# Performance work log

Measured on AMD Instinct MI355X. Metric: run time of the kernel, lower is better.

## Reference

```python
"""Hybrid decoder trunk: 4 pre-RMSNorm residual layers (YOCO-style dual path).

Layers 0..N_A-1 : chunked causal gMLP spatial-gating token mixer + causal ConvFFN.
After layer N_A-1: one shared K/V/forget-gate side computed from the residual stream.
Layers N_A..DEPTH-1 : forgetting attention (FoX) reading the shared K/V/forget-gate
                     cumulative sums, own query/output-gate projections, + ConvFFN.
Final RMSNorm.

Input  x: (BATCH, SEQ, D_MODEL) float32
Output  : (BATCH, SEQ, D_MODEL)
"""
import jax, jax.numpy as jnp
from jax import lax

D_MODEL = 2048
BATCH = 4
SEQ = 4096
DEPTH = 4

N_A = DEPTH // 2
N_B = DEPTH - N_A

CHUNK = 128
A_WIDTH = D_MODEL
A_GROUPS = 16
A_GROUP_DIM = A_WIDTH // A_GROUPS

N_HEADS = 16
HEAD_DIM = 128
ATT_WIDTH = N_HEADS * HEAD_DIM
Q_BLOCK = 128

FFN_DIM = 5632
CONV_W = 3

EPS = 1e-6


def rmsnorm(x, g):
    xf = x.astype(jnp.float32)
    r = lax.rsqrt(jnp.mean(xf * xf, axis=-1, keepdims=True) + EPS)
    return (xf * r).astype(x.dtype) * g


def chunked_gmlp(xn, w_in, v_norm, w_s, b_s, w_out):
    """u * (W_s v + b) with W_s a per-group causal (lower-triangular) CHUNK x CHUNK matrix."""
    B, S, _ = xn.shape
    z = jax.nn.gelu(xn @ w_in, approximate=False)
    u, v = jnp.split(z, 2, axis=-1)
    v = rmsnorm(v, v_norm)
    v = v.reshape(B, S // CHUNK, CHUNK, A_GROUPS, A_GROUP_DIM)
    causal = jnp.tril(jnp.ones((CHUNK, CHUNK), dtype=bool))
    w = jnp.where(causal[None], w_s, jnp.zeros_like(w_s))
    mixed = jnp.einsum('gts,bnsgc->bntgc', w, v) + b_s.T[:, :, None]
    gated = u * mixed.reshape(B, S, A_WIDTH)
    return gated @ w_out


def conv_ffn(xn, w_up, conv_w, conv_b, w_down):
    """up-projection -> causal depthwise conv (width 3) -> SiLU gate * value -> down."""
    S = xn.shape[1]
    h = xn @ w_up
    hp = jnp.pad(h, ((0, 0), (CONV_W - 1, 0), (0, 0)))
    h = sum(hp[:, k:k + S] * conv_w[k] for k in range(CONV_W)) + conv_b
    gate, val = jnp.split(h, 2, axis=-1)
    return (jax.nn.silu(gate) * val) @ w_down


def fox_shared_kv(h, kv_norm, w_kvf, b_f, k_norm):
    """Shared key side: keys (QK-normed), values, cumulative log forget gates."""
    B, S, _ = h.shape
    xn = rmsnorm(h, kv_norm)
    kvf = xn @ w_kvf
    k = kvf[..., :ATT_WIDTH].reshape(B, S, N_HEADS, HEAD_DIM)
    v = kvf[..., ATT_WIDTH:2 * ATT_WIDTH].reshape(B, S, N_HEADS, HEAD_DIM)
    f = kvf[..., 2 * ATT_WIDTH:] + b_f
    k = rmsnorm(k, k_norm).transpose(0, 2, 1, 3)
    v = v.transpose(0, 2, 1, 3)
    log_f = jax.nn.log_sigmoid(f.astype(jnp.float32))
    c = jnp.cumsum(log_f, axis=1).transpose(0, 2, 1)
    return k, v, c


def forgetting_attention(xn, w_qg, q_norm, w_out, k, v, c):
    """softmax(q.k/sqrt(d) + c[t] - c[s]) over s <= t, swept in 128-query blocks."""
    B, S, _ = xn.shape
    qg = xn @ w_qg
    q, g = jnp.split(qg, 2, axis=-1)
    q = rmsnorm(q.reshape(B, S, N_HEADS, HEAD_DIM), q_norm).transpose(0, 2, 1, 3)
    scale = HEAD_DIM ** -0.5
    outs = []
    for i in range(S // Q_BLOCK):
        lo, hi = i * Q_BLOCK, (i + 1) * Q_BLOCK
        qb = q[:, :, lo:hi]
        kb = k[:, :, :hi]
        vb = v[:, :, :hi]
        s = (jnp.einsum('bhqd,bhkd->bhqk', qb, kb).astype(jnp.float32) * scale
             + c[:, :, lo:hi, None] - c[:, :, None, :hi])
        mask = (lo + jnp.arange(Q_BLOCK))[:, None] >= jnp.arange(hi)[None, :]
        s = jnp.where(mask, s, -jnp.inf)
        p = jax.nn.softmax(s, axis=-1).astype(vb.dtype)
        outs.append(jnp.einsum('bhqk,bhkd->bhqd', p, vb))
    o = jnp.concatenate(outs, axis=2).transpose(0, 2, 1, 3).reshape(B, S, ATT_WIDTH)
    o = o * jax.nn.sigmoid(g)
    return o @ w_out


def setup_inputs(seed: int = 0) -> dict:
    key = jax.random.key(seed)
    ks = jax.random.split(key, 24)
    f32 = jnp.float32

    def nrm(k, shape, scale):
        return jax.random.normal(k, shape, f32) * scale

    def gain(k, shape):
        return 1.0 + 0.02 * jax.random.normal(k, shape, f32)

    return {
        "x": jax.random.normal(ks[0], (BATCH, SEQ, D_MODEL), f32),
        "a_norm": gain(ks[1], (N_A, D_MODEL)),
        "a_w_in": nrm(ks[2], (N_A, D_MODEL, 2 * A_WIDTH), D_MODEL ** -0.5),
        "a_v_norm": gain(ks[3], (N_A, A_WIDTH)),
        "a_w_s": nrm(ks[4], (N_A, A_GROUPS, CHUNK, CHUNK), 0.5 * CHUNK ** -0.5),
        "a_b_s": 1.0 + 0.1 * jax.random.normal(ks[5], (N_A, A_GROUPS, CHUNK), f32),
        "a_w_out": nrm(ks[6], (N_A, A_WIDTH, D_MODEL), A_WIDTH ** -0.5),
        "kv_norm": gain(ks[7], (D_MODEL,)),
        "w_kvf": nrm(ks[8], (D_MODEL, 2 * ATT_WIDTH + N_HEADS), D_MODEL ** -0.5),
        "b_f": jax.random.uniform(ks[9], (N_HEADS,), f32, 2.0, 5.0),
        "k_norm": gain(ks[10], (HEAD_DIM,)),
        "b_norm": gain(ks[11], (N_B, D_MODEL)),
        "b_w_qg": nrm(ks[12], (N_B, D_MODEL, 2 * ATT_WIDTH), D_MODEL ** -0.5),
        "q_norm": gain(ks[13], (N_B, HEAD_DIM)),
        "b_w_out": nrm(ks[14], (N_B, ATT_WIDTH, D_MODEL), ATT_WIDTH ** -0.5),
        "f_norm": gain(ks[15], (DEPTH, D_MODEL)),
        "f_w_up": nrm(ks[16], (DEPTH, D_MODEL, 2 * FFN_DIM), D_MODEL ** -0.5),
        "f_conv_w": jnp.zeros((DEPTH, CONV_W, 2 * FFN_DIM), f32).at[:, CONV_W - 1].set(1.0)
                    + nrm(ks[17], (DEPTH, CONV_W, 2 * FFN_DIM), 0.3),
        "f_conv_b": nrm(ks[18], (DEPTH, 2 * FFN_DIM), 0.01),
        "f_w_down": nrm(ks[19], (DEPTH, FFN_DIM, D_MODEL), FFN_DIM ** -0.5),
        "final_norm": gain(ks[20], (D_MODEL,)),
    }


def reference(x, a_norm, a_w_in, a_v_norm, a_w_s, a_b_s, a_w_out,
              kv_norm, w_kvf, b_f, k_norm,
              b_norm, b_w_qg, q_norm, b_w_out,
              f_norm, f_w_up, f_conv_w, f_conv_b, f_w_down, final_norm):
    h = x
    k_sh = v_sh = c_sh = None
    for l in range(DEPTH):
        if l < N_A:
            h = h + chunked_gmlp(rmsnorm(h, a_norm[l]), a_w_in[l], a_v_norm[l],
                                 a_w_s[l], a_b_s[l], a_w_out[l])
        else:
            j = l - N_A
            h = h + forgetting_attention(rmsnorm(h, b_norm[j]), b_w_qg[j], q_norm[j],
                                         b_w_out[j], k_sh, v_sh, c_sh)
        h = h + conv_ffn(rmsnorm(h, f_norm[l]), f_w_up[l], f_conv_w[l],
                         f_conv_b[l], f_w_down[l])
        if l == N_A - 1:
            k_sh, v_sh, c_sh = fox_shared_kv(h, kv_norm, w_kvf, b_f, k_norm)
    return rmsnorm(h, final_norm)
```

## Files before the change

### kernel.hip

```cpp
#include <hip/hip_runtime.h>
#include <hip/hip_cooperative_groups.h>
#include <hip/hip_bf16.h>
#include <cstdio>
#include <cstdint>
namespace cg = cooperative_groups;
#ifndef PROBE
#define PROBE 0
#endif
__device__ __forceinline__ int opaque_tid() { int t = threadIdx.x; asm volatile("" : "+v"(t)); return t; }
namespace pg8 {
#define PG8_LAS __attribute__((address_space(3)))
typedef unsigned short bf16_t;
typedef short bf16x8 __attribute__((ext_vector_type(8)));
typedef float f32x4 __attribute__((ext_vector_type(4)));
typedef unsigned u32x4 __attribute__((ext_vector_type(4)));
constexpr int BM = 256, BK = 64, HALF = 128, HTB = HALF * BK * 2  , STAGE_BYTES = 8 * HTB, NXCD = 8, WGM = 8;

__host__ __device__ __forceinline__ int lds_byte(int r, int c) { const int st = (r >> 4) * 2 + (c >> 5), rr = r & 15, cc = c & 31, ob = rr * 64 + cc * 2; return st * 1024 + (ob ^ (((ob >> 9) & 1) << 5)); }
__host__ __device__ __forceinline__ void stage_rc(int b, int& R, int& C) { const int st = b / 1024, sb = b % 1024, swz = sb ^ (((sb >> 9) & 1) << 5); R = (st >> 1) * 16 + swz / 64; C = (st & 1) * 32 + (swz % 64) / 2; }
__host__ __device__ __forceinline__ int perm32(int rho) { const int n = rho >> 4, i = rho & 15; return 8 * (i >> 2) + 4 * n + (i & 3); }

struct Unit { int pm, pn; };
struct Gemm { const bf16_t* A; const bf16_t* Bt; int M, N, K; };

struct StaticOrder {
    int nM, nN, nwg, G, c;
    __host__ __device__ void init(int M, int N, int G_, int c_) { nM = M / BM; nN = N / BM; nwg = nM * nN; G = G_; c = c_; }
    __host__ __device__ bool next(int i, Unit& u) const {
        const long L = (long)i * G + c; if (L >= nwg) return false;
        int wgid = (int)L; { const int q = nwg / NXCD, r = nwg % NXCD, xcd = wgid % NXCD, off = wgid / NXCD; wgid = (xcd < r ? xcd * (q + 1) : r * (q + 1) + (xcd - r) * q) + off; }
        const int nig = WGM * nN, gid = wgid / nig, fm = gid * WGM, gsz = (nM - fm) < WGM ? (nM - fm) : WGM;
        u.pm = fm + ((wgid % nig) % gsz); u.pn = (wgid % nig) / gsz; return true;
    }
    __device__ __forceinline__ void a_ready(const Unit&) const {}
    __device__ __forceinline__ void done(const Unit&) const {}
};

__device__ __forceinline__ unsigned cvt_pk_bf16(float lo, float hi) { unsigned r; asm volatile("v_cvt_pk_bf16_f32 %0, %1, %2" : "=v"(r) : "v"(lo), "v"(hi)); return r; }
typedef float f32x2 __attribute__((ext_vector_type(2)));
__device__ __forceinline__ f32x2 gelu_pk(f32x2 v) {
    const f32x2 av = __builtin_elementwise_abs(v), d = av * 0.2316418882f + 1.0f;
    f32x2 t; t.x = __builtin_amdgcn_rcpf(d.x); t.y = __builtin_amdgcn_rcpf(d.y);
    f32x2 q = t * 0.5307027145f + (-0.7265760135f); q = q * t + 0.7107068705f; q = q * t + (-0.142248368f); q = q * t + 0.127414796f; q = q * t;
    const f32x2 s = (v * v) * (-0.72134752044f);
    f32x2 e; e.x = __builtin_amdgcn_exp2f(s.x); e.y = __builtin_amdgcn_exp2f(s.y);
    const f32x2 m = v * (q * e), r = v - m;
    f32x2 o; o.x = v.x < 0.f ? m.x : r.x; o.y = v.y < 0.f ? m.y : r.y; return o;
}
constexpr float RS_INV = 1.0f / 2048.0f, RS_EPS = 1e-6f;
template <int MODE, bool RSCALE> struct EpiBf {
    static constexpr bool PERM = true, AFTER_DRAIN = false;
    bf16_t* O; int ldc; int split_pn; float* ss; const float* rs;
    __device__ __forceinline__ void operator()(const f32x4 (&acc)[2][2][4][2], const Unit& u, int wr, int wc, int fr, int fq) const {
        const int row0 = u.pm * BM + wr * 64 + fr, col0 = u.pn * BM + wc * 32 + 8 * fq;
        const bool up = u.pn >= split_pn;
        float rr[2][4];
#pragma unroll
        for (int ai = 0; ai < 2; ++ai)
#pragma unroll
            for (int m = 0; m < 4; ++m) { rr[ai][m] = 1.f;
                if (RSCALE) { const f32x4* p = (const f32x4*)(rs + (size_t)(row0 + ai * HALF + m * 16) * 32 + fq * 8); const f32x4 a = p[0], b = p[1];
                    float t = ((a[0] + a[1]) + (a[2] + a[3])) + ((b[0] + b[1]) + (b[2] + b[3])); t += __shfl_xor(t, 16); t += __shfl_xor(t, 32); rr[ai][m] = 1.0f / sqrtf(t * RS_INV + RS_EPS); } }
#pragma unroll
        for (int ai = 0; ai < 2; ++ai)
#pragma unroll
            for (int m = 0; m < 4; ++m) { const int row = row0 + ai * HALF + m * 16; bf16_t* rowp = O + (size_t)row * ldc + col0; float s = 0.f;
#pragma unroll
                for (int bj = 0; bj < 2; ++bj) { f32x4 v0 = acc[ai][bj][m][0], v1 = acc[ai][bj][m][1];
                    if (RSCALE) { v0 = v0 * rr[ai][m]; v1 = v1 * rr[ai][m]; }
                    if (MODE == 1) { f32x2 a = gelu_pk((f32x2){v0[0], v0[1]}), b = gelu_pk((f32x2){v0[2], v0[3]}), c = gelu_pk((f32x2){v1[0], v1[1]}), d = gelu_pk((f32x2){v1[2], v1[3]});
                        v0 = (f32x4){a.x, a.y, b.x, b.y}; v1 = (f32x4){c.x, c.y, d.x, d.y};
                        s += (v0[0] * v0[0] + v0[1] * v0[1]) + (v0[2] * v0[2] + v0[3] * v0[3]) + (v1[0] * v1[0] + v1[1] * v1[1]) + (v1[2] * v1[2] + v1[3] * v1[3]); }
                    if (MODE == 2) { if (up) {
#pragma unroll
                        for (int e = 0; e < 4; ++e) { v0[e] = __builtin_amdgcn_rcpf(1.0f + __builtin_amdgcn_exp2f(-1.4426950408889634f * v0[e])); v1[e] = __builtin_amdgcn_rcpf(1.0f + __builtin_amdgcn_exp2f(-1.4426950408889634f * v1[e])); } } }
                    u32x4 w; w.x = cvt_pk_bf16(v0[0], v0[1]); w.y = cvt_pk_bf16(v0[2], v0[3]); w.z = cvt_pk_bf16(v1[0], v1[1]); w.w = cvt_pk_bf16(v1[2], v1[3]);
                    *(u32x4*)(rowp + bj * HALF) = w; }
                if (MODE == 1) { if (up) { s += __shfl_xor(s, 16); s += __shfl_xor(s, 32); if (fq == 0) ss[(size_t)row * 32 + (u.pn - split_pn) * 4 + wc] = s; } } }
    }
};
struct EpiRes {
    static constexpr bool PERM = true, AFTER_DRAIN = false;
    const float* base; float* out; bf16_t* hb; float* rss; int ldc;
    __device__ __forceinline__ void operator()(const f32x4 (&acc)[2][2][4][2], const Unit& u, int wr, int wc, int fr, int fq) const {
        const int row0 = u.pm * BM + wr * 64 + fr, col0 = u.pn * BM + wc * 32 + 8 * fq;
#pragma unroll
        for (int ai = 0; ai < 2; ++ai)
#pragma unroll
            for (int m = 0; m < 4; ++m) { const int row = row0 + ai * HALF + m * 16; const size_t off = (size_t)row * ldc + col0; f32x4 b[2][2]; float s = 0.f;
#pragma unroll
                for (int bj = 0; bj < 2; ++bj)
#pragma unroll
                    for (int n = 0; n < 2; ++n) b[bj][n] = *(const f32x4*)(base + off + bj * HALF + n * 4);
#pragma unroll
                for (int bj = 0; bj < 2; ++bj) { const f32x4 o0 = b[bj][0] + acc[ai][bj][m][0], o1 = b[bj][1] + acc[ai][bj][m][1];
                    *(f32x4*)(out + off + bj * HALF) = o0; *(f32x4*)(out + off + bj * HALF + 4) = o1;
                    u32x4 w; w.x = cvt_pk_bf16(o0[0], o0[1]); w.y = cvt_pk_bf16(o0[2], o0[3]); w.z = cvt_pk_bf16(o1[0], o1[1]); w.w = cvt_pk_bf16(o1[2], o1[3]);
                    *(u32x4*)(hb + off + bj * HALF) = w;
                    s += ((o0[0] * o0[0] + o0[1] * o0[1]) + (o0[2] * o0[2] + o0[3] * o0[3])) + ((o1[0] * o1[0] + o1[1] * o1[1]) + (o1[2] * o1[2] + o1[3] * o1[3])); }
                s += __shfl_xor(s, 16); s += __shfl_xor(s, 32); if (fq == 0) rss[(size_t)row * 32 + u.pn * 4 + wc] = s;
                if (m & 1) asm volatile("" ::: "memory"); }
    }
};
template <class Epi, class Sched, bool ALIGN_EPI = false, bool SP2 = false>
__device__ __forceinline__ void gemm_phase(PG8_LAS unsigned char* lds, const Gemm g, const Sched& S, const Epi& E) {
    const int tid = opaque_tid(), wid = __builtin_amdgcn_readfirstlane(tid >> 6), lane = tid & 63, wr = wid >> 2, wc = wid & 3, fr = lane & 15, fq = lane >> 4;
    const int K = g.K, nt = K / BK;
    unsigned voffA[2], voffB[2];
#pragma unroll
    for (int i = 0; i < 2; ++i) { int R, C; stage_rc(tid * 16 + i * 8192, R, C); const int Rb = Epi::PERM ? ((R & ~31) + perm32(R & 31)) : R;
        voffA[i] = (unsigned)(R * K + C) * 2u; voffB[i] = (unsigned)(Rb * K + C) * 2u; }
    const size_t kstep = (size_t)(BK * 2);
    const size_t hstep = (size_t)HALF * K * 2;
    const size_t tstep = 2 * hstep;
    const unsigned ldsw = (unsigned)wid * 1024u;
// ... 45 lines not shown
            const char* a1 = cA + (size_t)(t + 1) * kstep;
            const char* a2 = last ? nA : cA + (size_t)(t + 2) * kstep; const char* b2 = last ? nB : cB + (size_t)(t + 2) * kstep;
            const char* a3 = a2 + kstep; const char* b3 = b2 + kstep;
            if (last && has_next) S.a_ready(nxt);
            if constexpr (SP2) {
            PG8_LDB(B0, 0, 0); PG8_LDB(B1, 0, 1); PG8_SCHED; PG8_LDA(At, 0, 0); PG8_STAGE(PG8_SA(1, 1), a1 + hstep, voffA);
            PG8_WAIT_V(8); PG8_WAIT_L(0); PG8_BAR; PG8_MMA(0, 0, At, B0); PG8_MMA(0, 1, At, B1); PG8_BAR; PG8_SCHED;
            PG8_LDA(At, 0, 1); PG8_STAGE(PG8_SB(0, 0), b2, voffB); PG8_STAGE(PG8_SB(0, 1), b2 + hstep, voffB); PG8_STAGE(PG8_SA(0, 0), a2, voffA);
            PG8_WAIT_V(8); PG8_WAIT_L(0); PG8_BAR; PG8_MMA(1, 0, At, B0); PG8_MMA(1, 1, At, B1); PG8_BAR; PG8_SCHED;
            PG8_LDB(B0, 1, 0); PG8_LDB(B1, 1, 1); PG8_SCHED; PG8_LDA(At, 1, 0); PG8_STAGE(PG8_SA(0, 1), a2 + hstep, voffA);
            PG8_WAIT_V(8); PG8_WAIT_L(0); PG8_BAR; PG8_MMA(0, 0, At, B0); PG8_MMA(0, 1, At, B1); PG8_BAR; PG8_SCHED;
            PG8_LDA(At, 1, 1); PG8_STAGE(PG8_SB(1, 0), b3, voffB); PG8_STAGE(PG8_SB(1, 1), b3 + hstep, voffB); PG8_STAGE(PG8_SA(1, 0), a3, voffA);
            PG8_WAIT_V(8); PG8_WAIT_L(0); PG8_BAR; PG8_MMA(1, 0, At, B0); PG8_MMA(1, 1, At, B1); PG8_BAR; PG8_SCHED;
            } else {
            PG8_LDB(B0, 0, 0); PG8_SCHED; PG8_LDA(At, 0, 0); PG8_STAGE(PG8_SA(1, 1), a1 + hstep, voffA);
            PG8_WAIT_L(8); PG8_BAR; PG8_WAIT_L(0); PG8_MMA(0, 0, At, B0); PG8_BAR; PG8_SCHED;
            PG8_LDB(B1, 0, 1); PG8_STAGE(PG8_SB(0, 0), b2, voffB);
            PG8_BAR; PG8_WAIT_L(0); PG8_MMA(0, 1, At, B1); PG8_BAR;
            PG8_LDA(At, 0, 1); PG8_STAGE(PG8_SA(0, 0), a2, voffA);
            PG8_BAR; PG8_WAIT_L(0); PG8_MMA(1, 0, At, B0); PG8_BAR; PG8_SCHED;
            PG8_STAGE(PG8_SB(0, 1), b2 + hstep, voffB);
            PG8_WAIT_V(6); PG8_BAR; PG8_MMA(1, 1, At, B1); PG8_BAR;
            PG8_LDB(B0, 1, 0); PG8_SCHED; PG8_LDA(At, 1, 0); PG8_STAGE(PG8_SA(0, 1), a2 + hstep, voffA);
            PG8_WAIT_L(8); PG8_BAR; PG8_WAIT_L(0); PG8_MMA(0, 0, At, B0); PG8_BAR; PG8_SCHED;
            PG8_LDB(B1, 1, 1); PG8_STAGE(PG8_SB(1, 0), b3, voffB);
            PG8_BAR; PG8_WAIT_L(0); PG8_MMA(0, 1, At, B1); PG8_BAR;
            PG8_LDA(At, 1, 1); PG8_STAGE(PG8_SA(1, 0), a3, voffA);
            PG8_BAR; PG8_WAIT_L(0); PG8_MMA(1, 0, At, B0); PG8_BAR; PG8_SCHED;
            PG8_STAGE(PG8_SB(1, 1), b3 + hstep, voffB);
            PG8_WAIT_V(6); PG8_BAR; PG8_MMA(1, 1, At, B1); PG8_BAR;
            }
        }
        if constexpr (ALIGN_EPI) { if (wr == 0) PG8_BAR; }
        if constexpr (!Epi::AFTER_DRAIN) { E(acc, cur, wr, wc, fr, fq); S.done(cur); }
        if (!has_next) break;
#pragma unroll
        for (int a = 0; a < 2; ++a)
#pragma unroll
            for (int b = 0; b < 2; ++b)
#pragma unroll
                for (int m = 0; m < 4; ++m)
#pragma unroll
                    for (int n = 0; n < 2; ++n) acc[a][b][m][n] = (f32x4){0.f, 0.f, 0.f, 0.f};
        cur = nxt; cA = nA; cB = nB; ++ui;
        if constexpr (ALIGN_EPI) { if (wr == 1) PG8_BAR; }
    }
    PG8_WAIT_V(0);
    if constexpr (!ALIGN_EPI) { if (wr == 0) PG8_BAR; }
    PG8_BAR;
    if constexpr (Epi::AFTER_DRAIN) { E.fused(acc, cur, wr, wc, fr, fq, lds, wid, lane); S.done(cur); }
#undef PG8_SA
#undef PG8_SB
#undef PG8_STAGE
#undef PG8_LDA
#undef PG8_LDB
#undef PG8_MMA
#undef PG8_WAIT_V
#undef PG8_WAIT_L
#undef PG8_BAR
#undef PG8_SCHED
}
}
namespace att {
constexpr int D = 128, LDQ = 4096, LDK = 4096, LDO = 2048, LDG = 4096;
constexpr float THR = 8.f; constexpr bool WSKIP = false;
typedef unsigned u32x4_t __attribute__((ext_vector_type(4)));
typedef short bf16x8_t __attribute__((ext_vector_type(8)));
__device__ __forceinline__ bf16x8_t ka_frag(unsigned lo, unsigned up, int hi) {
    u32x4_t w;
    w.x = 0x3f803f80u; w.y = 0x3f80u | (((lo & 0xffffu) ^ 0x8000u) << 16); w.z = ((lo >> 16) ^ 0x8000u) | (((up & 0xffffu) ^ 0x8000u) << 16); w.w = 0u;
    if (hi) { w.x = 0u; w.y = 0u; w.z = 0u; }
    return __builtin_bit_cast(bf16x8_t, w);
}
__device__ __forceinline__ bf16x8_t qa_frag(unsigned lo, unsigned up, int hi) {
    u32x4_t w;
    w.x = lo; w.y = (up & 0xffffu) | 0x3f800000u; w.z = 0x3f803f80u; w.w = 0u;
    if (hi) { w.x = 0u; w.y = 0u; w.z = 0u; }
    return __builtin_bit_cast(bf16x8_t, w);
}
constexpr float SCALE = 0.08838834764831845f;
constexpr int NW = 8, QBLK = 32, KVBLK = 64, QB = NW * QBLK;
constexpr int SHM_V = KVBLK * D * 2, SHM_K = KVBLK * D * 2;
constexpr int ATT_LDS_BYTES = 2 * SHM_V + 2 * SHM_K + NW * 64 * 4;

using bf16 = __hip_bfloat16;
typedef short bf16x8 __attribute__((ext_vector_type(8)));
typedef short s16x4 __attribute__((ext_vector_type(4)));
typedef float f32x16 __attribute__((ext_vector_type(16)));
typedef float f32x4 __attribute__((ext_vector_type(4)));
typedef unsigned u32x4 __attribute__((ext_vector_type(4)));
template <class A, class Bt> struct same_t { static constexpr bool v = false; };
template <class A> struct same_t<A, A> { static constexpr bool v = true; };

#define KSWZ(row, colB) ((row) * 256 + ((colB) ^ (((row) & 7) << 4)))
#define SBAR() __builtin_amdgcn_sched_barrier(0)
__device__ __forceinline__ int v_st(int k, int c) { const int kk = (k & ~0xC) | ((k & 4) << 1) | ((k & 8) >> 1); return ((kk >> 3) * 4 + (c >> 5)) * 512 + ((kk & 7) * 32 + (c & 31)) * 2; }
__device__ __forceinline__ int v_rd_base(int lane) { return ((lane & 3) << 3) | (((lane >> 2) & 3) << 6) | (((lane >> 4) & 1) << 5) | (((lane >> 5) & 1) << 8); }
// ... 197 lines not shown
        for (int d0 = 0; d0 < 8; ++d0) S.qr[d0] = pack8(S.tq[2 * d0], S.tq[2 * d0 + 1]); }
    __syncthreads();
#undef RESC
#undef KBASE
#undef ACT
#undef MASKT
#undef SEAM_K0
#undef HALF_STEP
}
#undef ROW
#undef VMW
#undef VMWN
#undef SLOAD_H
#undef SWRITE_HK
#undef SWRITE_HV
#undef SWRITE_H
#undef SLOAD_F
#undef SWRITE_KF
#undef SWRITE_VF

__host__ __device__ inline int swa_nx(int nqb, int nramp) { return (nramp + 1) / 2 + (nqb - nramp); }
struct SwaItem { int bh, qb0, qb1; };
__device__ __forceinline__ SwaItem swa_decode(int L, int nqb, int nx) {
    SwaItem it; const int xcd = L & 7, k = L >> 3, gi = k / nx, r = k - gi * nx;
    it.bh = gi * 8 + xcd; const int x = r;
    it.qb0 = x; it.qb1 = nqb - 1 - x;
    return it;
}
struct AttnT { const bf16* Q; const bf16* K; const bf16* V; bf16* O; const unsigned short* G; const unsigned long long* CA; };
__device__ __forceinline__ BlockRef<bf16, bf16> swa_ref(const SwaItem& it, int pass, const AttnT& T, int seq, int nh) {
    const int qb = pass ? it.qb1 : it.qb0, b = it.bh / nh, h = it.bh % nh; const size_t tok0 = (size_t)b * seq;
    BlockRef<bf16, bf16> r;
    r.Q = T.Q + (tok0 + (size_t)qb * QB) * LDQ + h * D; r.O = T.O + (tok0 + (size_t)qb * QB) * LDO + h * D; r.G = T.G + (tok0 + (size_t)qb * QB) * LDG + h * D;
    r.K = T.K + tok0 * LDK + h * D; r.V = T.V + tok0 * LDK + h * D; r.CA = T.CA + (size_t)it.bh * seq; r.P0 = qb * QB;
    return r;
}
__device__ __forceinline__ void attn_phase(char* lds, const AttnT& T, int nb, int nh, int seq) {
    const int W = 1 << 30, nqb = seq / QB, nx = nqb / 2, total = nx * nb * nh, stride = gridDim.x;
    int L = blockIdx.x; if (L >= total) return;
    SwaItem it = swa_decode(L, nqb, nx); int pass = 0;
    BlockRef<bf16, bf16> cur = swa_ref(it, 0, T, seq, nh);
    Seam<bf16> S;
    causal_swa_prime<bf16, bf16>(cur, W, lds, S);
    for (;;) {
        const bool more_pass = pass == 0 && it.qb1 != it.qb0, more_item = L + stride < total, last = !more_pass && !more_item;
        SwaItem itn = it; int passn = pass + 1, Ln = L;
        if (!more_pass) { passn = 0; Ln = more_item ? L + stride : L; itn = swa_decode(Ln, nqb, nx); }
        const BlockRef<bf16, bf16> nxt = last ? cur : swa_ref(itn, passn, T, seq, nh);
        causal_swa_block<bf16, bf16>(cur, nxt, seq, W, lds, S);
        if (last) break;
        cur = nxt; it = itn; pass = passn; L = Ln;
    }
}
#undef KSWZ
#undef SBAR
}
constexpr int DM = 2048, NB = 4, SEQ = 4096, MT = NB * SEQ, FF = 5632, FF2 = 2 * FF, NH = 16, HD = 128, CH = 128, NG = 16;
constexpr float EPS = 1e-6f;
constexpr int NWAVES = 8, NTHREADS = NWAVES * 64;
constexpr size_t MiB = 1u << 20;
constexpr size_t WS_BAR = 0, BAR_ZERO_BYTES = 16384;
constexpr size_t WS_LOGF = 1 * MiB;
constexpr size_t WS_CA = 2 * MiB;
constexpr size_t WS_WSB = 4 * MiB;
constexpr size_t WS_WF = 5 * MiB;
constexpr size_t WS_W_AIN = 6 * MiB;
constexpr size_t WS_W_AOUT = WS_W_AIN + 32 * MiB;
// ... 172 lines not shown
    }
}
__device__ __forceinline__ void scan_seq(const float* logf, unsigned long long* CA, int seq, int lane) {
    const int b = seq >> 4, hh = seq & 15;
    const float* lf = logf + ((size_t)b * SEQ + (size_t)lane * 64) * 16 + hh;
    float v[64];
#pragma unroll
    for (int i = 0; i < 64; ++i) v[i] = lf[i * 16];
#pragma unroll
    for (int i = 1; i < 64; ++i) v[i] += v[i - 1];
    const float tot = v[63]; float t = tot;
#pragma unroll
    for (int o = 1; o < 64; o <<= 1) { const float y = __shfl_up(t, o); if (lane >= o) t += y; }
    const float excl = t - tot;
    unsigned long long* out = CA + (size_t)seq * SEQ + lane * 64;
#pragma unroll
    for (int i = 0; i < 64; ++i) { const float c = (excl + v[i]) * 11.313708498984761f;
        const unsigned h1 = pk2(c, 0.f) & 0xffffu; const float r1 = c - bf_lo(h1);
        const unsigned h2 = pk2(r1, 0.f) & 0xffffu; const float r2 = r1 - bf_lo(h2);
        const unsigned h3 = pk2(r2, 0.f) & 0xffffu;
        out[i] = (unsigned long long)(h1 | (h2 << 16)) | ((unsigned long long)h3 << 32); }
}
__device__ __forceinline__ void spatial_phase(LAS unsigned char* ldsp, const bf16_t* Z, const float* ssp, const bf16_t* wsb, const float* vnorm, const float* bs, bf16_t* GATED, int wave, int lane) {
    const int fr = lane & 15, fq = lane >> 4;
    for (int item = blockIdx.x; item < (MT / CH) * NG; item += gridDim.x) {
        const int ch = item >> 4, g = item & 15, row0 = ch * CH, cw = g * 128 + wave * 16;
        LAS float* rvs = (LAS float*)ldsp;
        __syncthreads();
        { const int t_ = wave * 64 + lane; if (t_ < CH) { const f32x4* p = (const f32x4*)(ssp + (size_t)(row0 + t_) * 32); float sq = 0.f;
#pragma unroll
            for (int q = 0; q < 8; ++q) { const f32x4 v = p[q]; sq += (v.x + v.y) + (v.z + v.w); }
            rvs[t_] = 1.0f / sqrtf(sq * (1.0f / DM) + EPS); } }
        __syncthreads();
        bf16x8 vf[4];
#pragma unroll
        for (int ks = 0; ks < 4; ++ks) {
            const bf16_t* vp = Z + (size_t)(row0 + 32 * ks + 8 * fq) * 4096 + 2048 + cw + fr; float x[8];
#pragma unroll
            for (int i = 0; i < 8; ++i) x[i] = __uint_as_float((unsigned)vp[(size_t)i * 4096] << 16) * rvs[32 * ks + 8 * fq + i];
            u32x4 w; w.x = pk2(x[0], x[1]); w.y = pk2(x[2], x[3]); w.z = pk2(x[4], x[5]); w.w = pk2(x[6], x[7]); vf[ks] = __builtin_bit_cast(bf16x8, w);
        }
        f32x4 acc[8];
#pragma unroll
        for (int m = 0; m < 8; ++m) { acc[m] = (f32x4){0.f, 0.f, 0.f, 0.f};
#pragma unroll
            for (int ks = 0; ks < 4; ++ks) if (32 * ks <= 16 * m + 15) {
                const bf16x8 wf = *(const bf16x8*)(wsb + ((size_t)(g * 128 + 16 * m + fr) * 128 + 32 * ks + 8 * fq));
                acc[m] = __builtin_amdgcn_mfma_f32_16x16x32_bf16(vf[ks], wf, acc[m], 0, 0, 0); } }
        const f32x4 vn = *(const f32x4*)(vnorm + cw + 4 * fq);
#pragma unroll
        for (int m = 0; m < 8; ++m) { const int t = 16 * m + fr; const size_t row = (size_t)(row0 + t); const float bias = bs[g * 128 + t];
            const u32x2 uu = *(const u32x2*)(Z + row * 4096 + cw + 4 * fq);
            const float o0 = bf_lo(uu.x) * (acc[m][0] * vn[0] + bias), o1 = bf_hi(uu.x) * (acc[m][1] * vn[1] + bias), o2 = bf_lo(uu.y) * (acc[m][2] * vn[2] + bias), o3 = bf_hi(uu.y) * (acc[m][3] * vn[3] + bias);
            u32x2 w; w.x = pk2(o0, o1); w.y = pk2(o2, o3); *(u32x2*)(GATED + row * DM + cw + 4 * fq) = w; }
    }
}
__device__ __forceinline__ void conv_phase(const bf16_t* BIG, const float* cw, const float* cb, bf16_t* ACT) {
    constexpr int NQ = FF / 8, RS = 32, NTASK = NQ * (MT / RS);
    const int tid_ = opaque_tid();
    for (int T = blockIdx.x * NTHREADS + tid_; T < NTASK; T += gridDim.x * NTHREADS) {
        const int q = T % NQ, strip = T / NQ, j0 = 8 * q, pg = (q >> 4) * 256 + (q & 15) * 8, row0 = strip * RS;
        float wg[3][8], wv[3][8], bg[8], bv[8];
#pragma unroll
        for (int k = 0; k < 3; ++k)
#pragma unroll
            for (int e = 0; e < 8; ++e) { wg[k][e] = cw[(size_t)k * FF2 + j0 + e]; wv[k][e] = cw[(size_t)k * FF2 + FF + j0 + e]; }
#pragma unroll
        for (int e = 0; e < 8; ++e) { bg[e] = cb[j0 + e]; bv[e] = cb[FF + j0 + e]; }
        const bf16_t* src = BIG + (size_t)row0 * FF2 + pg; bf16_t* dst = ACT + (size_t)row0 * FF + j0;
        u32x4 g2 = {0u, 0u, 0u, 0u}, g1 = g2, v2 = g2, v1 = g2;
        if ((row0 & (SEQ - 1)) != 0) { g2 = *(const u32x4*)(src - 2 * (size_t)FF2); v2 = *(const u32x4*)(src - 2 * (size_t)FF2 + 128); g1 = *(const u32x4*)(src - (size_t)FF2); v1 = *(const u32x4*)(src - (size_t)FF2 + 128); }
        for (int i0 = 0; i0 < RS; i0 += 8) {
            u32x4 gc[8], vc[8];
#pragma unroll
            for (int i = 0; i < 8; ++i) { gc[i] = *(const u32x4*)(src + (size_t)(i0 + i) * FF2); vc[i] = *(const u32x4*)(src + (size_t)(i0 + i) * FF2 + 128); }
#pragma unroll
            for (int i = 0; i < 8; ++i) { u32x4 o;
#pragma unroll
                for (int p = 0; p < 4; ++p) {
                    const float ga = wg[0][2 * p] * bf_lo(g2[p]) + wg[1][2 * p] * bf_lo(g1[p]) + wg[2][2 * p] * bf_lo(gc[i][p]) + bg[2 * p];
                    const float gb = wg[0][2 * p + 1] * bf_hi(g2[p]) + wg[1][2 * p + 1] * bf_hi(g1[p]) + wg[2][2 * p + 1] * bf_hi(gc[i][p]) + bg[2 * p + 1];
                    const float va = wv[0][2 * p] * bf_lo(v2[p]) + wv[1][2 * p] * bf_lo(v1[p]) + wv[2][2 * p] * bf_lo(vc[i][p]) + bv[2 * p];
                    const float vb = wv[0][2 * p + 1] * bf_hi(v2[p]) + wv[1][2 * p + 1] * bf_hi(v1[p]) + wv[2][2 * p + 1] * bf_hi(vc[i][p]) + bv[2 * p + 1];
                    const float sa = ga * __builtin_amdgcn_rcpf(1.0f + __builtin_amdgcn_exp2f(-1.4426950408889634f * ga)), sb = gb * __builtin_amdgcn_rcpf(1.0f + __builtin_amdgcn_exp2f(-1.4426950408889634f * gb));
                    o[p] = pk2(sa * va, sb * vb); }
                *(u32x4*)(dst + (size_t)(i0 + i) * FF) = o; g2 = g1; g1 = gc[i]; v2 = v1; v1 = vc[i]; }
        }
    }
}

typedef const Args __attribute__((address_space(4))) CArgs;
__device__ __forceinline__ CArgs* kargs() { CArgs* p = (CArgs*)__builtin_amdgcn_kernarg_segment_ptr(); asm volatile("" : "+s"(p)); return p; }
#define PTRS \
    CArgs* ap_ = kargs(); unsigned char* ws = ap_->ws; float* h = ap_->out; (void)ws; (void)h; \
    const float* x = ap_->in[0]; const float* a_norm = ap_->in[1]; const float* a_w_in = ap_->in[2]; const float* a_v_norm = ap_->in[3]; const float* a_w_s = ap_->in[4]; const float* a_b_s = ap_->in[5]; \
    const float* a_w_out = ap_->in[6]; const float* kv_norm = ap_->in[7]; const float* w_kvf = ap_->in[8]; const float* b_f = ap_->in[9]; const float* k_norm = ap_->in[10]; const float* b_norm = ap_->in[11]; \
    const float* b_w_qg = ap_->in[12]; const float* q_norm = ap_->in[13]; const float* b_w_out = ap_->in[14]; const float* f_norm = ap_->in[15]; const float* f_w_up = ap_->in[16]; const float* f_conv_w = ap_->in[17]; \
    const float* f_conv_b = ap_->in[18]; const float* f_w_down = ap_->in[19]; const float* final_norm = ap_->in[20]; \
    (void)x; (void)a_norm; (void)a_w_in; (void)a_v_norm; (void)a_w_s; (void)a_b_s; (void)a_w_out; (void)kv_norm; (void)w_kvf; (void)b_f; (void)k_norm; (void)b_norm; (void)b_w_qg; (void)q_norm; (void)b_w_out; \
    (void)f_norm; (void)f_w_up; (void)f_conv_w; (void)f_conv_b; (void)f_w_down; (void)final_norm; \
    float* VSS = (float*)(ws + WS_SSP); float* LOGF = (float*)(ws + WS_LOGF); unsigned long long* CA = (unsigned long long*)(ws + WS_CA); \
    bf16_t* WSB = (bf16_t*)(ws + WS_WSB); bf16_t* WFH = (bf16_t*)(ws + WS_WF); bf16_t* WFL = WFH + 16 * DM; \
    bf16_t* W_AIN = (bf16_t*)(ws + WS_W_AIN); bf16_t* W_AOUT = (bf16_t*)(ws + WS_W_AOUT); bf16_t* W_KV = (bf16_t*)(ws + WS_W_KV); bf16_t* W_QG = (bf16_t*)(ws + WS_W_QG); \
    bf16_t* W_BOUT = (bf16_t*)(ws + WS_W_BOUT); bf16_t* W_UP = (bf16_t*)(ws + WS_W_UP); bf16_t* W_DN = (bf16_t*)(ws + WS_W_DN); \
    bf16_t* HB = (bf16_t*)(ws + WS_XN); float* RSS = (float*)(ws + WS_XN2); bf16_t* KVB = (bf16_t*)(ws + WS_KV); bf16_t* BIG = (bf16_t*)(ws + WS_BIG); bf16_t* ACT = (bf16_t*)(ws + WS_ACT); \
    (void)VSS; (void)LOGF; (void)CA; (void)WSB; (void)WFH; (void)WFL; (void)W_AIN; (void)W_AOUT; (void)W_KV; (void)W_QG; (void)W_BOUT; (void)W_UP; (void)W_DN; (void)HB; (void)RSS; (void)KVB; (void)BIG; (void)ACT;
typedef pg8::EpiBf<1, true> EPI_A1; typedef pg8::EpiBf<0, true> EPI_KV; typedef pg8::EpiBf<2, true> EPI_QG; typedef pg8::EpiBf<0, true> EPI_UP;
#define GEMM_PHASE(EPI, Aptr, Bptr, NN, KK, ...) do { pg8::Gemm g_{Aptr, Bptr, MT, NN, KK}; pg8::StaticOrder S_; S_.init(MT, NN, G, (int)blockIdx.x); EPI E_{__VA_ARGS__}; \
    pg8::gemm_phase<EPI, pg8::StaticOrder, true, true>(ldsp, g_, S_, E_); } while (0)

__global__ void __launch_bounds__(NTHREADS, 2) fwd_megakernel(Args a) {
    extern __shared__ __attribute__((aligned(16))) unsigned char lds[];
    cg::grid_group grid = cg::this_grid();
#define GSYNC_CG() do { asm volatile("s_waitcnt vmcnt(0)" ::: "memory"); grid.sync(); } while (0)
#define GSYNC() xcd_barrier(xbar)
    const int wave = __builtin_amdgcn_readfirstlane(threadIdx.x >> 6);
    const int G = gridDim.x, gw = blockIdx.x * NWAVES + wave, NGW = G * NWAVES;
    LAS unsigned char* ldsp = (LAS unsigned char*)lds;
    if (threadIdx.x < 16) ((LAS unsigned*)(ldsp + MISC_OFF))[threadIdx.x] = 0u;
    __syncthreads();
    const XcdBarrier xbar = xcd_barrier_post((unsigned*)(kargs()->ws + WS_BAR), (volatile LAS unsigned*)(ldsp + MISC_OFF));

    {
        PTRS
        const int tid = opaque_tid(), lane = tid & 63;
        const int gt = blockIdx.x * NTHREADS + tid, NGT = G * NTHREADS;
        for (int i = gt; i < 2 * NG * CH * CH / 8; i += NGT) {
            const int e0 = i * 8, s0 = e0 & 127, t = (e0 >> 7) & 127; const f32x4 w0 = *(const f32x4*)(a_w_s + e0), w1 = *(const f32x4*)(a_w_s + e0 + 4);
            float y[8] = {w0.x, w0.y, w0.z, w0.w, w1.x, w1.y, w1.z, w1.w};
#pragma unroll
            for (int e = 0; e < 8; ++e) if (s0 + e > t) y[e] = 0.f;
            u32x4 o; o.x = pk2(y[0], y[1]); o.y = pk2(y[2], y[3]); o.z = pk2(y[4], y[5]); o.w = pk2(y[6], y[7]); *(u32x4*)(WSB + e0) = o; }
        for (int i = gt; i < 16 * DM; i += NGT) { const int n = i / DM, k = i % DM; const float w = kv_norm[k] * w_kvf[(size_t)k * 4112 + 4096 + n];
            const unsigned hi = pk2(w, 0.f) & 0xffffu; WFH[i] = (bf16_t)hi; WFL[i] = (bf16_t)(pk2(w - bf_lo(hi), 0.f) & 0xffffu); }
        LAS float* scr = (LAS float*)(ldsp + wave * TR_LDS_PER_WAVE);
        for (int it = gw; it < 48128 * (PROBE == 4 ? 2 : 1); it += NGW) {
            int r = it % 48128, K = DM, ld, ncols, mode = 0; const float* W; const float* g = nullptr; bf16_t* WT;
            if (r < 4096) { const int l = r >> 11; r &= 2047; W = a_w_in + (size_t)l * DM * 4096; g = a_norm + l * DM; WT = W_AIN + (size_t)l * 4096 * DM; ld = 4096; ncols = 4096; }
            else if ((r -= 4096) < 2048) { const int l = r >> 10; r &= 1023; W = a_w_out + (size_t)l * DM * DM; WT = W_AOUT + (size_t)l * DM * DM; ld = DM; ncols = DM; }
            else if ((r -= 2048) < 2048) { W = w_kvf; g = kv_norm; WT = W_KV; ld = 4112; ncols = 4096; }
            else if ((r -= 2048) < 4096) { const int l = r >> 11; r &= 2047; W = b_w_qg + (size_t)l * DM * 4096; g = b_norm + l * DM; WT = W_QG + (size_t)l * 4096 * DM; ld = 4096; ncols = 4096; }
            else if ((r -= 4096) < 2048) { const int l = r >> 10; r &= 1023; W = b_w_out + (size_t)l * DM * DM; WT = W_BOUT + (size_t)l * DM * DM; ld = DM; ncols = DM; }
            else if ((r -= 2048) < 22528) { const int l = r / 5632; r -= l * 5632; W = f_w_up + (size_t)l * DM * FF2; g = f_norm + l * DM; WT = W_UP + (size_t)l * FF2 * DM; ld = FF2; ncols = FF2; mode = 1; }
            else { r -= 22528; const int l = r / 2816; r -= l * 2816; W = f_w_down + (size_t)l * FF * DM; WT = W_DN + (size_t)l * DM * FF; K = FF; ld = DM; ncols = DM; }
            transpose_item(W, K, ld, ncols, g, WT, mode, scr, r, lane);
        }
        for (int m = gw; m < MT; m += NGW) {
            const f32x4* xr = (const f32x4*)(x + (size_t)m * DM) + lane; u32x2* o = (u32x2*)(HB + (size_t)m * DM) + lane; float sq = 0.f;
#pragma unroll
            for (int j = 0; j < 8; ++j) { const f32x4 v = xr[64 * j]; sq += (v.x * v.x + v.y * v.y) + (v.z * v.z + v.w * v.w); u32x2 w; w.x = pk2(v.x, v.y); w.y = pk2(v.z, v.w); o[64 * j] = w; }
            sq = wave_sum(sq); if (lane < 32) RSS[(size_t)m * 32 + lane] = lane == 0 ? sq : 0.f;
        }
    }
    GSYNC_CG();

    for (int l = 0; l < 4; ++l) {
        if (l < 2) {
            { PTRS GEMM_PHASE(EPI_A1, HB, W_AIN + (size_t)l * 4096 * DM, 4096, DM, BIG, 4096, 8, VSS, RSS); }
            GSYNC();
            for (int rep_ = 0; rep_ < (PROBE == 6 ? 2 : 1); ++rep_) { if (rep_) GSYNC();
            { PTRS const int lane = opaque_tid() & 63;
              spatial_phase(ldsp, BIG, VSS, WSB + (size_t)l * NG * CH * CH, a_v_norm + (size_t)l * DM, a_b_s + (size_t)l * NG * CH, ACT, wave, lane); } }
            GSYNC();
        } else {
            const int j = l - 2;
            if (j == 0) { PTRS const int lane = opaque_tid() & 63; fgate_rows(h, WFH, WFL, b_f, LOGF, gw, NGW, lane);
                          GEMM_PHASE(EPI_KV, HB, W_KV, 4096, DM, KVB, 4096, 1 << 30, nullptr, RSS); }
            { PTRS GEMM_PHASE(EPI_QG, HB, W_QG + (size_t)j * 4096 * DM, 4096, DM, BIG, 4096, 8, nullptr, RSS); }
            GSYNC();
            { PTRS const int lane = opaque_tid() & 63;
              if (j == 0) { if (blockIdx.x < 8) scan_seq(LOGF, CA, blockIdx.x * 8 + wave, lane); headnorm_rows(KVB, 4096, k_norm, gw, NGW, lane); }
              headnorm_rows(BIG, 4096, q_norm + (size_t)j * HD, gw, NGW, lane); }
            GSYNC();
            for (int rep_ = 0; rep_ < (PROBE == 2 ? 2 : 1); ++rep_) {
            { PTRS att::AttnT T{(const att::bf16*)BIG, (const att::bf16*)KVB, (const att::bf16*)(KVB + 2048), (att::bf16*)ACT, BIG + 2048, CA};
              att::attn_phase((char*)lds, T, NB, NH, SEQ); }
            GSYNC(); }
        }
        { PTRS const bf16_t* Wt = l < 2 ? W_AOUT + (size_t)l * DM * DM : W_BOUT + (size_t)(l - 2) * DM * DM;
          GEMM_PHASE(pg8::EpiRes, ACT, Wt, DM, DM, l == 0 ? x : (const float*)h, h, HB, RSS, DM); }
        GSYNC();
        { PTRS GEMM_PHASE(EPI_UP, HB, W_UP + (size_t)l * FF2 * DM, FF2, DM, BIG, FF2, 1 << 30, nullptr, RSS); }
        GSYNC();
#if PROBE == 1
        { PTRS GEMM_PHASE(EPI_UP, HB, W_UP + (size_t)l * FF2 * DM, FF2, DM, BIG, FF2, 1 << 30, nullptr, RSS); }
        GSYNC();
#endif
        { PTRS conv_phase(BIG, f_conv_w + (size_t)l * 3 * FF2, f_conv_b + (size_t)l * FF2, ACT); }
        GSYNC();
#if PROBE == 3
        { PTRS conv_phase(BIG, f_conv_w + (size_t)l * 3 * FF2, f_conv_b + (size_t)l * FF2, ACT); }
        GSYNC();
#endif
        { PTRS GEMM_PHASE(pg8::EpiRes, ACT, W_DN + (size_t)l * DM * FF, DM, FF, h, h, HB, RSS, DM); }
        GSYNC();
    }
#if PROBE == 7
    for (int rep_ = 0; rep_ < 20; ++rep_) GSYNC();
#endif
    { PTRS const int lane = opaque_tid() & 63; norm_rows<true>(h, final_norm, h, gw, NGW, lane); }
}

extern "C" void kernel_launch(void* const* d_in, const int* in_sizes, int n_in, void* d_out, int out_size, void* d_ws, size_t ws_size, hipStream_t stream) {
    static int grid = 0;
    if (grid == 0) {
        if (n_in != 21 || out_size != MT * DM || ws_size < WS_END) { fprintf(stderr, "kernel_launch: unexpected shapes (n_in %d out %d ws %zu, need ws >= %zu)\n", n_in, out_size, ws_size, (size_t)WS_END); grid = -1; return; }
        int dev = 0, cus = 0, per_cu = 0;
        (void)hipGetDevice(&dev); (void)hipDeviceGetAttribute(&cus, hipDeviceAttributeMultiprocessorCount, dev);
// ... 16 lines not shown
```

Measured before the change: 8.290 ms.

## Store shared K/V head-major and stage gMLP V tile through LDS

The KV projection epilogue now writes K and V in a head-major layout (batch*head, seq, 128), so the attention phase reads each head's keys and values as contiguous rows instead of striding by 4096 elements. The K-norm pass and attention pointers are updated to match. Separately, the spatial gMLP phase stages the scaled V tile into LDS with coalesced vector loads rather than doing strided scalar global loads per lane. A PROBE-gated double epilogue is also added for timing experiments. The risk is extra LDS traffic and a sync in the spatial phase, plus scattered stores in the KV epilogue.

```diff
diff --git a/kernel.hip b/kernel.hip
--- a/kernel.hip
+++ b/kernel.hip
@@ -48,8 +48,8 @@
     f32x2 o; o.x = v.x < 0.f ? m.x : r.x; o.y = v.y < 0.f ? m.y : r.y; return o;
 }
 constexpr float RS_INV = 1.0f / 2048.0f, RS_EPS = 1e-6f;
-template <int MODE, bool RSCALE> struct EpiBf {
-    static constexpr bool PERM = true, AFTER_DRAIN = false;
+template <int MODE, bool RSCALE, bool HEADMAJOR = false> struct EpiBf {
+    static constexpr bool PERM = true, AFTER_DRAIN = false, IDEMPOTENT = true;
     bf16_t* O; int ldc; int split_pn; float* ss; const float* rs;
     __device__ __forceinline__ void operator()(const f32x4 (&acc)[2][2][4][2], const Unit& u, int wr, int wc, int fr, int fq) const {
         const int row0 = u.pm * BM + wr * 64 + fr, col0 = u.pn * BM + wc * 32 + 8 * fq;
@@ -64,7 +64,9 @@
 #pragma unroll
         for (int ai = 0; ai < 2; ++ai)
 #pragma unroll
-            for (int m = 0; m < 4; ++m) { const int row = row0 + ai * HALF + m * 16; bf16_t* rowp = O + (size_t)row * ldc + col0; float s = 0.f;
+            for (int m = 0; m < 4; ++m) { const int row = row0 + ai * HALF + m * 16; float s = 0.f;
+                bf16_t* rowp = HEADMAJOR ? O + (u.pn >= 8 ? (size_t)16384 * 2048 : (size_t)0) + ((size_t)((row >> 12) * 16 + 2 * (u.pn & 7)) * 4096 + (row & 4095)) * 128 + wc * 32 + 8 * fq
+                                         : O + (size_t)row * ldc + col0;
 #pragma unroll
                 for (int bj = 0; bj < 2; ++bj) { f32x4 v0 = acc[ai][bj][m][0], v1 = acc[ai][bj][m][1];
                     if (RSCALE) { v0 = v0 * rr[ai][m]; v1 = v1 * rr[ai][m]; }
@@ -75,12 +77,12 @@
 #pragma unroll
                         for (int e = 0; e < 4; ++e) { v0[e] = __builtin_amdgcn_rcpf(1.0f + __builtin_amdgcn_exp2f(-1.4426950408889634f * v0[e])); v1[e] = __builtin_amdgcn_rcpf(1.0f + __builtin_amdgcn_exp2f(-1.4426950408889634f * v1[e])); } } }
                     u32x4 w; w.x = cvt_pk_bf16(v0[0], v0[1]); w.y = cvt_pk_bf16(v0[2], v0[3]); w.z = cvt_pk_bf16(v1[0], v1[1]); w.w = cvt_pk_bf16(v1[2], v1[3]);
-                    *(u32x4*)(rowp + bj * HALF) = w; }
+                    *(u32x4*)(rowp + (HEADMAJOR ? (size_t)bj * 4096 * 128 : (size_t)bj * HALF)) = w; }
                 if (MODE == 1) { if (up) { s += __shfl_xor(s, 16); s += __shfl_xor(s, 32); if (fq == 0) ss[(size_t)row * 32 + (u.pn - split_pn) * 4 + wc] = s; } } }
     }
 };
 struct EpiRes {
-    static constexpr bool PERM = true, AFTER_DRAIN = false;
+    static constexpr bool PERM = true, AFTER_DRAIN = false, IDEMPOTENT = false;
     const float* base; float* out; bf16_t* hb; float* rss; int ldc;
     __device__ __forceinline__ void operator()(const f32x4 (&acc)[2][2][4][2], const Unit& u, int wr, int wc, int fr, int fq) const {
         const int row0 = u.pm * BM + wr * 64 + fr, col0 = u.pn * BM + wc * 32 + 8 * fq;
@@ -192,7 +194,11 @@
             }
         }
         if constexpr (ALIGN_EPI) { if (wr == 0) PG8_BAR; }
-        if constexpr (!Epi::AFTER_DRAIN) { E(acc, cur, wr, wc, fr, fq); S.done(cur); }
+        if constexpr (!Epi::AFTER_DRAIN) { E(acc, cur, wr, wc, fr, fq);
+#if PROBE == 8
+            if constexpr (Epi::IDEMPOTENT) E(acc, cur, wr, wc, fr, fq);
+#endif
+            S.done(cur); }
         if (!has_next) break;
 #pragma unroll
         for (int a = 0; a < 2; ++a)
@@ -222,7 +228,7 @@
 }
 }
 namespace att {
-constexpr int D = 128, LDQ = 4096, LDK = 4096, LDO = 2048, LDG = 4096;
+constexpr int D = 128, LDQ = 4096, LDK = 128, LDO = 2048, LDG = 4096;
 constexpr float THR = 8.f; constexpr bool WSKIP = false;
 typedef unsigned u32x4_t __attribute__((ext_vector_type(4)));
 typedef short bf16x8_t __attribute__((ext_vector_type(8)));
@@ -486,7 +492,7 @@
     const int qb = pass ? it.qb1 : it.qb0, b = it.bh / nh, h = it.bh % nh; const size_t tok0 = (size_t)b * seq;
     BlockRef<bf16, bf16> r;
     r.Q = T.Q + (tok0 + (size_t)qb * QB) * LDQ + h * D; r.O = T.O + (tok0 + (size_t)qb * QB) * LDO + h * D; r.G = T.G + (tok0 + (size_t)qb * QB) * LDG + h * D;
-    r.K = T.K + tok0 * LDK + h * D; r.V = T.V + tok0 * LDK + h * D; r.CA = T.CA + (size_t)it.bh * seq; r.P0 = qb * QB;
+    r.K = T.K + (size_t)it.bh * seq * D; r.V = T.V + (size_t)it.bh * seq * D; r.CA = T.CA + (size_t)it.bh * seq; r.P0 = qb * QB;
     return r;
 }
 __device__ __forceinline__ void attn_phase(char* lds, const AttnT& T, int nb, int nh, int seq) {
@@ -725,14 +731,23 @@
             for (int q = 0; q < 8; ++q) { const f32x4 v = p[q]; sq += (v.x + v.y) + (v.z + v.w); }
             rvs[t_] = 1.0f / sqrtf(sq * (1.0f / DM) + EPS); } }
         __syncthreads();
+        LAS unsigned* VS = (LAS unsigned*)(ldsp + 1024);
+        { const int t_ = wave * 64 + lane, srow = t_ >> 2, c0 = (t_ & 3) * 32; const float rv = rvs[srow];
+          const u32x4* gp = (const u32x4*)(Z + (size_t)(row0 + srow) * 4096 + 2048 + g * 128 + c0); u32x4 q[4];
+#pragma unroll
+          for (int jj = 0; jj < 4; ++jj) q[jj] = gp[jj];
+#pragma unroll
+          for (int jj = 0; jj < 4; ++jj) { LAS unsigned* d = VS + srow * 65 + (c0 >> 1) + jj * 4;
+#pragma unroll
+              for (int e = 0; e < 4; ++e) d[e] = pk2(bf_lo(q[jj][e]) * rv, bf_hi(q[jj][e]) * rv); } }
+        __syncthreads();
         bf16x8 vf[4];
-#pragma unroll
-        for (int ks = 0; ks < 4; ++ks) {
-            const bf16_t* vp = Z + (size_t)(row0 + 32 * ks + 8 * fq) * 4096 + 2048 + cw + fr; float x[8];
-#pragma unroll
-            for (int i = 0; i < 8; ++i) x[i] = __uint_as_float((unsigned)vp[(size_t)i * 4096] << 16) * rvs[32 * ks + 8 * fq + i];
-            u32x4 w; w.x = pk2(x[0], x[1]); w.y = pk2(x[2], x[3]); w.z = pk2(x[4], x[5]); w.w = pk2(x[6], x[7]); vf[ks] = __builtin_bit_cast(bf16x8, w);
-        }
+        { const LAS unsigned short* vs16 = (const LAS unsigned short*)VS + wave * 16 + fr;
+#pragma unroll
+          for (int ks = 0; ks < 4; ++ks) { unsigned hv[8];
+#pragma unroll
+              for (int i = 0; i < 8; ++i) hv[i] = vs16[(32 * ks + 8 * fq + i) * 130];
+              u32x4 w; w.x = hv[0] | (hv[1] << 16); w.y = hv[2] | (hv[3] << 16); w.z = hv[4] | (hv[5] << 16); w.w = hv[6] | (hv[7] << 16); vf[ks] = __builtin_bit_cast(bf16x8, w); } }
         f32x4 acc[8];
 #pragma unroll
         for (int m = 0; m < 8; ++m) { acc[m] = (f32x4){0.f, 0.f, 0.f, 0.f};
@@ -798,7 +813,7 @@
     bf16_t* W_BOUT = (bf16_t*)(ws + WS_W_BOUT); bf16_t* W_UP = (bf16_t*)(ws + WS_W_UP); bf16_t* W_DN = (bf16_t*)(ws + WS_W_DN); \
     bf16_t* HB = (bf16_t*)(ws + WS_XN); float* RSS = (float*)(ws + WS_XN2); bf16_t* KVB = (bf16_t*)(ws + WS_KV); bf16_t* BIG = (bf16_t*)(ws + WS_BIG); bf16_t* ACT = (bf16_t*)(ws + WS_ACT); \
     (void)VSS; (void)LOGF; (void)CA; (void)WSB; (void)WFH; (void)WFL; (void)W_AIN; (void)W_AOUT; (void)W_KV; (void)W_QG; (void)W_BOUT; (void)W_UP; (void)W_DN; (void)HB; (void)RSS; (void)KVB; (void)BIG; (void)ACT;
-typedef pg8::EpiBf<1, true> EPI_A1; typedef pg8::EpiBf<0, true> EPI_KV; typedef pg8::EpiBf<2, true> EPI_QG; typedef pg8::EpiBf<0, true> EPI_UP;
+typedef pg8::EpiBf<1, true> EPI_A1; typedef pg8::EpiBf<0, true, true> EPI_KV; typedef pg8::EpiBf<2, true> EPI_QG; typedef pg8::EpiBf<0, true> EPI_UP;
 #define GEMM_PHASE(EPI, Aptr, Bptr, NN, KK, ...) do { pg8::Gemm g_{Aptr, Bptr, MT, NN, KK}; pg8::StaticOrder S_; S_.init(MT, NN, G, (int)blockIdx.x); EPI E_{__VA_ARGS__}; \
     pg8::gemm_phase<EPI, pg8::StaticOrder, true, true>(ldsp, g_, S_, E_); } while (0)
 
@@ -862,11 +877,11 @@
             { PTRS GEMM_PHASE(EPI_QG, HB, W_QG + (size_t)j * 4096 * DM, 4096, DM, BIG, 4096, 8, nullptr, RSS); }
             GSYNC();
             { PTRS const int lane = opaque_tid() & 63;
-              if (j == 0) { if (blockIdx.x < 8) scan_seq(LOGF, CA, blockIdx.x * 8 + wave, lane); headnorm_rows(KVB, 4096, k_norm, gw, NGW, lane); }
+              if (j == 0) { if (blockIdx.x < 8) scan_seq(LOGF, CA, blockIdx.x * 8 + wave, lane); headnorm_rows(KVB, 2048, k_norm, gw, NGW, lane); }
               headnorm_rows(BIG, 4096, q_norm + (size_t)j * HD, gw, NGW, lane); }
             GSYNC();
             for (int rep_ = 0; rep_ < (PROBE == 2 ? 2 : 1); ++rep_) {
-            { PTRS att::AttnT T{(const att::bf16*)BIG, (const att::bf16*)KVB, (const att::bf16*)(KVB + 2048), (att::bf16*)ACT, BIG + 2048, CA};
+            { PTRS att::AttnT T{(const att::bf16*)BIG, (const att::bf16*)KVB, (const att::bf16*)(KVB + (size_t)MT * 2048), (att::bf16*)ACT, BIG + 2048, CA};
               att::attn_phase((char*)lds, T, NB, NH, SEQ); }
             GSYNC(); }
         }
```

New measurement: 8.215 ms. About the same (-0.9%).
